# Optimization experiments

Hardware: AMD Instinct MI355X
Metric: run time of the kernel (lower is better)

The kernel has to match this reference:

```python
"""Hybrid streaming-encoder trunk: interleaved forgetting-attention / RG-LRU layers, each
wrapped in a Conformer-style macaron pair of half-step SwiGLU FFNs, pre-RMSNorm, one final RMSNorm.

Layer i uses token mixer (i mod 2): 0 -> forgetting attention (FoX), 1 -> Griffin RG-LRU block.
Inputs:  x (BATCH, SEQ, D_MODEL) float32 plus stacked per-layer / per-mixer parameters.
Output:  (BATCH, SEQ, D_MODEL).
"""
import jax, jax.numpy as jnp
from jax import lax

D_MODEL = 1024
BATCH = 2
SEQ = 8192
DEPTH = 2

N_MIXERS = 2
N_A = (DEPTH + 1) // 2
N_B = DEPTH // 2
FOX_HEADS = 16
FOX_HEAD_DIM = D_MODEL // FOX_HEADS
Q_BLOCK = 128
RNN_WIDTH = (4 * D_MODEL // 3) // 128 * 128
RNN_BLOCKS = 16
RNN_BLOCK_W = RNN_WIDTH // RNN_BLOCKS
CONV_WIDTH = 4
RG_C = 8.0
D_FF = (8 * D_MODEL // 3 + 255) // 256 * 256
RMS_EPS = 1e-6


def rmsnorm(x, g):
    xf = x.astype(jnp.float32)
    y = xf * lax.rsqrt(jnp.mean(xf * xf, axis=-1, keepdims=True) + RMS_EPS)
    return (y * g.astype(jnp.float32)).astype(x.dtype)


def swiglu(h, w_gu, w_down):
    g, u = jnp.split(h @ w_gu, 2, axis=-1)
    return (jax.nn.silu(g) * u) @ w_down


def forgetting_attention_mixer(h, w_in, b_f, w_out):
    """FoX: softmax attention with logit[t,s] += sum_{s<j<=t} log f_j, causal per frame, no RoPE."""
    B, T, _ = h.shape
    proj = h @ w_in
    q, k, v, f_logit = jnp.split(proj, [D_MODEL, 2 * D_MODEL, 3 * D_MODEL], axis=-1)
    q = q.reshape(B, T, FOX_HEADS, FOX_HEAD_DIM)
    k = k.reshape(B, T, FOX_HEADS, FOX_HEAD_DIM)
    v = v.reshape(B, T, FOX_HEADS, FOX_HEAD_DIM)
    log_f = jax.nn.log_sigmoid(f_logit.astype(jnp.float32) + b_f.astype(jnp.float32))
    F = jnp.transpose(jnp.cumsum(log_f, axis=1), (0, 2, 1))
    scale = FOX_HEAD_DIM ** -0.5
    k_pos = jnp.arange(T)

    def q_block(i):
        start = i * Q_BLOCK
        qb = lax.dynamic_slice_in_dim(q, start, Q_BLOCK, axis=1)
        Fq = lax.dynamic_slice_in_dim(F, start, Q_BLOCK, axis=2)
        s = jnp.einsum('bqhd,bkhd->bhqk', qb, k, preferred_element_type=jnp.float32) * scale
        s = s + Fq[..., :, None] - F[..., None, :]
        q_pos = start + jnp.arange(Q_BLOCK)
        s = jnp.where(k_pos[None, :] <= q_pos[:, None], s, -jnp.inf)
        p = jax.nn.softmax(s, axis=-1)
        return jnp.einsum('bhqk,bkhd->bqhd', p.astype(v.dtype), v)

    out = lax.map(q_block, jnp.arange(T // Q_BLOCK))
    out = jnp.moveaxis(out, 0, 1).reshape(B, T, D_MODEL)
    return out @ w_out


def _lru_combine(c1, c2):
    a1, b1 = c1
    a2, b2 = c2
    return a1 * a2, a2 * b1 + b2


def rglru_mixer(h, w_in, conv_w, conv_b, w_a, b_a, w_i, b_i, lam, w_out):
    """Griffin recurrent block: GeLU gate branch * (causal conv4 -> RG-LRU) branch."""
    B, T, _ = h.shape
    gate_br, rec_br = jnp.split(h @ w_in, 2, axis=-1)
    gate_br = jax.nn.gelu(gate_br)
    xp = jnp.pad(rec_br, ((0, 0), (CONV_WIDTH - 1, 0), (0, 0)))
    xc = conv_b + xp[:, 0:T] * conv_w[0]
    for j in range(1, CONV_WIDTH):
        xc = xc + xp[:, j:j + T] * conv_w[j]
    xb = xc.reshape(B, T, RNN_BLOCKS, RNN_BLOCK_W)
    r = jax.nn.sigmoid((jnp.einsum('btnc,ncd->btnd', xb, w_a).reshape(B, T, RNN_WIDTH) + b_a).astype(jnp.float32))
    gi = jax.nn.sigmoid((jnp.einsum('btnc,ncd->btnd', xb, w_i).reshape(B, T, RNN_WIDTH) + b_i).astype(jnp.float32))
    log_a = -RG_C * r * jax.nn.softplus(-lam.astype(jnp.float32))
    a = jnp.exp(log_a)
    b = jnp.sqrt(-jnp.expm1(2.0 * log_a)) * (gi * xc.astype(jnp.float32))
    _, hs = lax.associative_scan(_lru_combine, (a, b), axis=1)
    y = hs.astype(h.dtype) * gate_br
    return y @ w_out


def _normal(key, shape, fan_in):
    return jax.random.normal(key, shape, jnp.float32) * (fan_in ** -0.5)


def _gain(key, shape):
    return 1.0 + 0.05 * jax.random.normal(key, shape, jnp.float32)


def setup_inputs(seed: int = 0) -> dict:
    key = jax.random.key(seed)
    ks = jax.random.split(key, 24)
    D, R = D_MODEL, RNN_WIDTH
    a0 = jax.random.uniform(ks[20], (N_B, R), jnp.float32, 0.9, 0.999)
    s0 = a0 ** (1.0 / RG_C)
    return {
        "x": jax.random.normal(ks[0], (BATCH, SEQ, D), jnp.float32),
        "ffn1_norm": _gain(ks[1], (DEPTH, D)),
        "ffn1_w_gu": _normal(ks[2], (DEPTH, D, 2 * D_FF), D),
        "ffn1_w_down": _normal(ks[3], (DEPTH, D_FF, D), D_FF),
        "mix_norm": _gain(ks[4], (DEPTH, D)),
        "ffn2_norm": _gain(ks[5], (DEPTH, D)),
        "ffn2_w_gu": _normal(ks[6], (DEPTH, D, 2 * D_FF), D),
        "ffn2_w_down": _normal(ks[7], (DEPTH, D_FF, D), D_FF),
        "fox_w_in": _normal(ks[8], (N_A, D, 3 * D + FOX_HEADS), D),
        "fox_b_f": 2.0 + 0.5 * jax.random.normal(ks[9], (N_A, FOX_HEADS), jnp.float32),
        "fox_w_out": _normal(ks[10], (N_A, D, D), D),
        "lru_w_in": _normal(ks[11], (N_B, D, 2 * R), D),
        "lru_conv_w": _normal(ks[12], (N_B, CONV_WIDTH, R), CONV_WIDTH),
        "lru_conv_b": 0.02 * jax.random.normal(ks[13], (N_B, R), jnp.float32),
        "lru_w_a": _normal(ks[14], (N_B, RNN_BLOCKS, RNN_BLOCK_W, RNN_BLOCK_W), RNN_BLOCK_W),
        "lru_b_a": 0.02 * jax.random.normal(ks[15], (N_B, R), jnp.float32),
        "lru_w_i": _normal(ks[16], (N_B, RNN_BLOCKS, RNN_BLOCK_W, RNN_BLOCK_W), RNN_BLOCK_W),
        "lru_b_i": 0.02 * jax.random.normal(ks[17], (N_B, R), jnp.float32),
        "lru_lambda": jnp.log(s0) - jnp.log1p(-s0),
        "lru_w_out": _normal(ks[18], (N_B, R, D), R),
        "final_norm": _gain(ks[19], (D,)),
    }


def reference(x, ffn1_norm, ffn1_w_gu, ffn1_w_down, mix_norm, ffn2_norm, ffn2_w_gu, ffn2_w_down,
              fox_w_in, fox_b_f, fox_w_out, lru_w_in, lru_conv_w, lru_conv_b, lru_w_a, lru_b_a,
              lru_w_i, lru_b_i, lru_lambda, lru_w_out, final_norm):
    for i in range(DEPTH):
        x = x + 0.5 * swiglu(rmsnorm(x, ffn1_norm[i]), ffn1_w_gu[i], ffn1_w_down[i])
        h = rmsnorm(x, mix_norm[i])
        j = i // N_MIXERS
        if i % N_MIXERS == 0:
            m = forgetting_attention_mixer(h, fox_w_in[j], fox_b_f[j], fox_w_out[j])
        else:
            m = rglru_mixer(h, lru_w_in[j], lru_conv_w[j], lru_conv_b[j], lru_w_a[j], lru_b_a[j],
                            lru_w_i[j], lru_b_i[j], lru_lambda[j], lru_w_out[j])
        x = x + m
        x = x + 0.5 * swiglu(rmsnorm(x, ffn2_norm[i]), ffn2_w_gu[i], ffn2_w_down[i])
    return rmsnorm(x, final_norm)
```

## Files before the change

kernel.hip:

```cpp
#define DUP_PH -1
#define DUP_SYNC 0
#include <hip/hip_runtime.h>
#include <hip/hip_cooperative_groups.h>
#include <cstdio>
#include <cstdint>
namespace cg = cooperative_groups;
__device__ __forceinline__ int otid() { int t = (int)threadIdx.x; asm volatile("" : "+v"(t)); return t; }
__device__ __forceinline__ int osgpr(int v) { asm volatile("" : "+s"(v)); return v; }
namespace pg8 {
#define PG8_LAS __attribute__((address_space(3)))
typedef unsigned short bf16_t;
typedef short bf16x8 __attribute__((ext_vector_type(8)));
typedef float f32x4 __attribute__((ext_vector_type(4)));
typedef unsigned u32x4 __attribute__((ext_vector_type(4)));
constexpr int BM = 256, BK = 64, HALF = 128, HTB = HALF * BK * 2  , STAGE_BYTES = 8 * HTB, NXCD = 8, WGM = 8;

__host__ __device__ __forceinline__ int lds_byte(int r, int c) { const int st = (r >> 4) * 2 + (c >> 5), rr = r & 15, cc = c & 31, ob = rr * 64 + cc * 2; return st * 1024 + (ob ^ (((ob >> 9) & 1) << 5)); }
__host__ __device__ __forceinline__ void stage_rc(int b, int& R, int& C) { const int st = b / 1024, sb = b % 1024, swz = sb ^ (((sb >> 9) & 1) << 5); R = (st >> 1) * 16 + swz / 64; C = (st & 1) * 32 + (swz % 64) / 2; }
__host__ __device__ __forceinline__ int perm32(int rho) { const int n = rho >> 4, i = rho & 15; return 8 * (i >> 2) + 4 * n + (i & 3); }

struct Unit { int pm, pn; };
struct Gemm { const bf16_t* A; const bf16_t* Bt; int M, N, K; };

struct StaticOrder {
    int nM, nN, nwg, G, c;
    __host__ __device__ void init(int M, int N, int G_, int c_) { nM = M / BM; nN = N / BM; nwg = nM * nN; G = G_; c = c_; }
    __host__ __device__ bool next(int i, Unit& u) const {
        const long L = (long)i * G + c; if (L >= nwg) return false;
        int wgid = (int)L; { const int q = nwg / NXCD, r = nwg % NXCD, xcd = wgid % NXCD, off = wgid / NXCD; wgid = (xcd < r ? xcd * (q + 1) : r * (q + 1) + (xcd - r) * q) + off; }
        const int nig = WGM * nN, gid = wgid / nig, fm = gid * WGM, gsz = (nM - fm) < WGM ? (nM - fm) : WGM;
        u.pm = fm + ((wgid % nig) % gsz); u.pn = (wgid % nig) / gsz; return true;
    }
    __device__ __forceinline__ void a_ready(const Unit&) const {}
    __device__ __forceinline__ void done(const Unit&) const {}
};

__device__ __forceinline__ unsigned cvt_pk_bf16(float lo, float hi) { unsigned r; asm volatile("v_cvt_pk_bf16_f32 %0, %1, %2" : "=v"(r) : "v"(lo), "v"(hi)); return r; }
typedef float f32x2 __attribute__((ext_vector_type(2)));
__device__ __forceinline__ f32x2 gelu_pk(f32x2 v) {
    const f32x2 av = __builtin_elementwise_abs(v), d = av * 0.2316418882f + 1.0f;
// ... 30 lines not shown
    }
};

typedef unsigned u32x2 __attribute__((ext_vector_type(2)));
__device__ __forceinline__ float rstd_row(const float* ss, int row) {
    const float s = __hip_atomic_load(ss + row, __ATOMIC_RELAXED, __HIP_MEMORY_SCOPE_AGENT);
    return 1.0f / sqrtf(s * (1.0f / 1024.0f) + 1e-6f);
}
__device__ __forceinline__ float fast_sigmoid(float v) { return __builtin_amdgcn_rcpf(1.0f + __builtin_amdgcn_exp2f(-1.4426950408889634f * v)); }
struct EpiSwiGLU {
    static constexpr bool PERM = true, AFTER_DRAIN = false;
    bf16_t* H; const float* ss;
    __device__ __forceinline__ void operator()(const f32x4 (&acc)[2][2][4][2], const Unit& u, int wr, int wc, int fr, int fq) const {
        const int hc0 = u.pn * 128 + wc * 32 + 8 * fq;
#pragma unroll
        for (int ai = 0; ai < 2; ++ai)
#pragma unroll
            for (int m = 0; m < 4; ++m) { const int row = u.pm * BM + ai * HALF + wr * 64 + m * 16 + fr; const float rs = rstd_row(ss, row);
                float hv[8];
#pragma unroll
                for (int n = 0; n < 2; ++n)
#pragma unroll
                    for (int e = 0; e < 4; ++e) { const float g = acc[ai][0][m][n][e] * rs, uu = acc[ai][1][m][n][e] * rs; hv[4 * n + e] = g * fast_sigmoid(g) * uu; }
                u32x4 w; w.x = cvt_pk_bf16(hv[0], hv[1]); w.y = cvt_pk_bf16(hv[2], hv[3]); w.z = cvt_pk_bf16(hv[4], hv[5]); w.w = cvt_pk_bf16(hv[6], hv[7]);
                *(u32x4*)(H + (size_t)row * 2816 + hc0) = w; }
    }
};
struct EpiResid {
    static constexpr bool PERM = true, AFTER_DRAIN = false;
    const float* xin; float* xout; bf16_t* xb; float* ss; float alpha;
    __device__ __forceinline__ void operator()(const f32x4 (&acc)[2][2][4][2], const Unit& u, int wr, int wc, int fr, int fq) const {
        const int col0 = u.pn * BM + wc * 32 + 8 * fq;
#pragma unroll
        for (int ai = 0; ai < 2; ++ai)
#pragma unroll
            for (int m = 0; m < 4; ++m) { const int row = u.pm * BM + ai * HALF + wr * 64 + m * 16 + fr; const size_t off = (size_t)row * 1024 + col0; float s = 0.f;
                f32x4 xi[2][2];
#pragma unroll
                for (int bj = 0; bj < 2; ++bj) { xi[bj][0] = *(const f32x4*)(xin + off + bj * HALF); xi[bj][1] = *(const f32x4*)(xin + off + bj * HALF + 4); }
#pragma unroll
                for (int bj = 0; bj < 2; ++bj) { const f32x4 o0 = xi[bj][0] + acc[ai][bj][m][0] * alpha, o1 = xi[bj][1] + acc[ai][bj][m][1] * alpha;
                    *(f32x4*)(xout + off + bj * HALF) = o0; *(f32x4*)(xout + off + bj * HALF + 4) = o1;
                    s += (o0[0] * o0[0] + o0[1] * o0[1]) + (o0[2] * o0[2] + o0[3] * o0[3]) + (o1[0] * o1[0] + o1[1] * o1[1]) + (o1[2] * o1[2] + o1[3] * o1[3]);
                    u32x4 w; w.x = cvt_pk_bf16(o0[0], o0[1]); w.y = cvt_pk_bf16(o0[2], o0[3]); w.z = cvt_pk_bf16(o1[0], o1[1]); w.w = cvt_pk_bf16(o1[2], o1[3]);
                    *(u32x4*)(xb + off + bj * HALF) = w; }
                s += __shfl_xor(s, 16); s += __shfl_xor(s, 32);
                if (fq == 0) __hip_atomic_fetch_add(ss + row, s, __ATOMIC_RELAXED, __HIP_MEMORY_SCOPE_AGENT); }
    }
};
struct EpiQKV {
    static constexpr bool PERM = true, AFTER_DRAIN = false;
    bf16_t* Q; size_t split_stride; const float* ss; float scale0; float* nrm;
    __device__ __forceinline__ void operator()(const f32x4 (&acc)[2][2][4][2], const Unit& u, int wr, int wc, int fr, int fq) const {
        int colt = u.pn * BM; const int t = colt >> 10; bf16_t* base = Q + (size_t)t * split_stride; colt -= t << 10; const float sc = (t == 0) ? scale0 : 1.f;
        const int col0 = colt + wc * 32 + 8 * fq; float mx[2][2] = {{0.f, 0.f}, {0.f, 0.f}};
#pragma unroll
        for (int ai = 0; ai < 2; ++ai)
#pragma unroll
            for (int m = 0; m < 4; ++m) { const int row = u.pm * BM + ai * HALF + wr * 64 + m * 16 + fr; const float rs = rstd_row(ss, row) * sc; bf16_t* rowp = base + (size_t)row * 1024 + col0;
#pragma unroll
                for (int bj = 0; bj < 2; ++bj) { const f32x4 v0 = acc[ai][bj][m][0] * rs, v1 = acc[ai][bj][m][1] * rs;
                    { float q = (v0[0] * v0[0] + v0[1] * v0[1]) + (v0[2] * v0[2] + v0[3] * v0[3]) + (v1[0] * v1[0] + v1[1] * v1[1]) + (v1[2] * v1[2] + v1[3] * v1[3]);
                      q += __shfl_xor(q, 16); q += __shfl_xor(q, 32); mx[ai][bj] = fmaxf(mx[ai][bj], q); }
                    u32x4 w; w.x = cvt_pk_bf16(v0[0], v0[1]); w.y = cvt_pk_bf16(v0[2], v0[3]); w.z = cvt_pk_bf16(v1[0], v1[1]); w.w = cvt_pk_bf16(v1[2], v1[3]);
                    *(u32x4*)(rowp + bj * HALF) = w; } }
        if (t < 2) {
#pragma unroll
            for (int ai = 0; ai < 2; ++ai)
#pragma unroll
                for (int bj = 0; bj < 2; ++bj) { float q = mx[ai][bj]; q = fmaxf(q, __shfl_xor(q, 1)); q = fmaxf(q, __shfl_xor(q, 2)); q = fmaxf(q, __shfl_xor(q, 4)); q = fmaxf(q, __shfl_xor(q, 8));
                    const int head = (colt + bj * HALF + wc * 32) >> 6, rt = (u.pm * BM + ai * HALF + wr * 64) >> 6;
                    if (fr == 0 && fq == 0) nrm[(((size_t)t * 16 + head) * 256 + rt) * 2 + (wc & 1)] = q; } }
    }
};
__device__ __forceinline__ float gelu_tanh(float v) { const float u2 = 1.5957691216057308f * (v + 0.044715f * v * v * v); return v * fast_sigmoid(u2); }
struct EpiLruIn {
    static constexpr bool PERM = true, AFTER_DRAIN = false;
    bf16_t* GATE; bf16_t* REC; const float* ss;
    __device__ __forceinline__ void operator()(const f32x4 (&acc)[2][2][4][2], const Unit& u, int wr, int wc, int fr, int fq) const {
        const bool isg = u.pn < 5; bf16_t* base = isg ? GATE : REC; const int col0 = (isg ? u.pn : u.pn - 5) * BM + wc * 32 + 8 * fq;
#pragma unroll
        for (int ai = 0; ai < 2; ++ai)
#pragma unroll
            for (int m = 0; m < 4; ++m) { const int row = u.pm * BM + ai * HALF + wr * 64 + m * 16 + fr; const float rs = rstd_row(ss, row); bf16_t* rowp = base + (size_t)row * 1280 + col0;
#pragma unroll
                for (int bj = 0; bj < 2; ++bj) { f32x4 v0 = acc[ai][bj][m][0] * rs, v1 = acc[ai][bj][m][1] * rs;
                    if (isg) {
#pragma unroll
                        for (int e = 0; e < 4; ++e) { v0[e] = gelu_tanh(v0[e]); v1[e] = gelu_tanh(v1[e]); } }
                    u32x4 w; w.x = cvt_pk_bf16(v0[0], v0[1]); w.y = cvt_pk_bf16(v0[2], v0[3]); w.z = cvt_pk_bf16(v1[0], v1[1]); w.w = cvt_pk_bf16(v1[2], v1[3]);
                    *(u32x4*)(rowp + bj * HALF) = w; } }
    }
};
template <class Epi, class Sched, bool ALIGN_EPI = false, bool SP2 = false>
__device__ __forceinline__ void gemm_phase(PG8_LAS unsigned char* lds, const Gemm g, const Sched& S, const Epi& E) {
    const int tid = otid(), wid = __builtin_amdgcn_readfirstlane(tid >> 6), lane = tid & 63, wr = wid >> 2, wc = wid & 3, fr = lane & 15, fq = lane >> 4;
    const int K = g.K, nt = K / BK;
    unsigned voffA[2], voffB[2];
#pragma unroll
    for (int i = 0; i < 2; ++i) { int R, C; stage_rc(tid * 16 + i * 8192, R, C); const int Rb = Epi::PERM ? ((R & ~31) + perm32(R & 31)) : R;
        voffA[i] = (unsigned)(R * K + C) * 2u; voffB[i] = (unsigned)(Rb * K + C) * 2u; }
    const size_t kstep = (size_t)(BK * 2);
    const size_t hstep = (size_t)HALF * K * 2;
// ... 332 lines not shown
    #pragma unroll
    for(int i=0;i<4;++i){const int row=i*8+(lane>>3),ch=lane&7; const u32x4 v=*(const u32x4*)(stg+row*64+ch*8); ATTN_STORE16(Ow+(long)row*DM+ch*8,v);} }
  asm volatile("s_waitcnt lgkmcnt(0)\n\ts_barrier":::"memory");
  #undef DMA_K
  #undef BIAS_LD
  #undef BSUB4
  #undef BSUBALL
  #undef DMA_V
  #undef CMASK
  #undef START
  #undef RESC
  #undef ROT
}
constexpr int ATTN_LDS_BYTES=LDS_BYTES;
#undef SBAR
#undef WAIT_BAR
}
#define GAS __attribute__((address_space(1)))
#define LAS __attribute__((address_space(3)))
typedef unsigned short bf16;
typedef unsigned v4u __attribute__((ext_vector_type(4)));
typedef float f32x4 __attribute__((ext_vector_type(4)));
typedef float f32x2 __attribute__((ext_vector_type(2)));
typedef short bf16x8 __attribute__((ext_vector_type(8)));
constexpr int NWAVES = 8;
constexpr int M = 16384, D = 1024, T = 8192, FF = 2816, NGU = 5632, R = 1280, NH = 16, NQKV = 3072, NFOX = 3088;
constexpr size_t MiB = 1u << 20;
constexpr size_t WS_SS = 0;
constexpr size_t WS_LOGF = 1 * MiB;
constexpr size_t WS_LSUM = 2 * MiB;
constexpr size_t WS_WF = 5 * MiB;
constexpr size_t WS_WLG = 5 * MiB + 512 * 1024;
constexpr size_t WS_NRM = 6 * MiB + 65536;
constexpr size_t WS_SP = 6 * MiB;
constexpr size_t WS_WGU = 8 * MiB, WGU_BYTES = 11 * MiB;
constexpr size_t WS_WD = 52 * MiB, WD_BYTES = 5 * MiB + 512 * 1024;
constexpr size_t WS_WQKV = 74 * MiB, WS_WO = 80 * MiB, WS_WLIN = 82 * MiB, WS_WLOUT = 87 * MiB;
constexpr size_t WS_XB = 90 * MiB;
constexpr size_t WS_BIG = 122 * MiB;
constexpr size_t WS_END = 218 * MiB;
constexpr int LDS_BYTES = 147456;
constexpr float LOG2E = 1.4426950408889634f;

__device__ __forceinline__ unsigned f2bf(float f) { unsigned u = __builtin_bit_cast(unsigned, f); return (u + 0x7fffu + ((u >> 16) & 1u)) >> 16; }
__device__ __forceinline__ unsigned pk2(float lo, float hi) { return f2bf(lo) | (f2bf(hi) << 16); }
__device__ __forceinline__ float bf2f(unsigned short b) { return __builtin_bit_cast(float, (unsigned)b << 16); }
__device__ __forceinline__ float wave_sum(float v) {
#pragma unroll
    for (int o = 1; o < 64; o <<= 1) v += __shfl_xor(v, o);
    return v;
}

#define XB_TMO      128
#define XB_XCNT(j)  (256  + 64 * (j))
#define XB_XSUB(j)  (1280 + 64 * (j))
#define XB_XGEN(j)  (2304 + 64 * (j))
#define XB_TOP      3328
#define XB_TOPGEN   3392
#define XCD_BAR_WORDS 3456
#define XB_SPIN_CAP (1u << 18)

__device__ __forceinline__ unsigned xb_ld(unsigned* p)              { return __hip_atomic_load(p, __ATOMIC_RELAXED, __HIP_MEMORY_SCOPE_AGENT); }
__device__ __forceinline__ unsigned xb_add(unsigned* p, unsigned v) { return __hip_atomic_fetch_add(p, v, __ATOMIC_RELAXED, __HIP_MEMORY_SCOPE_AGENT); }
__device__ __forceinline__ unsigned xb_xcc_id() { return (unsigned)__builtin_amdgcn_s_getreg((3 << 11) | 20) & 0xFu; }
#define XB_SPIN(cond, bar) do { unsigned _sp = 0; while (cond) { __builtin_amdgcn_s_sleep(1); \
    if ((++_sp & 255u) == 0u) { if (xb_ld(&(bar)[XB_TMO])) break; if (_sp > XB_SPIN_CAP) { atomicAdd(&(bar)[XB_TMO], 1u); break; } } } } while (0)

struct XcdBarrier {
    unsigned* bar; unsigned x;
    volatile LAS unsigned* st;
};

__device__ __forceinline__ XcdBarrier xcd_barrier_post(unsigned* bar, volatile LAS unsigned* st) {
    XcdBarrier b; b.bar = bar; b.x = xb_xcc_id(); b.st = st;
    if (threadIdx.x == 0) (void)xb_add(&bar[XB_XCNT(b.x)], 1u);
    return b;
}
__device__ __forceinline__ void xcd_barrier_complete(unsigned* bar, unsigned x, unsigned& nloc, unsigned& nx) {
    const unsigned G = gridDim.x * gridDim.y * gridDim.z;
    unsigned sum, cnt, mine, sp = 0u;
    for (;;) {
        sum = 0u; cnt = 0u; mine = 0u;
// ... 207 lines not shown
        int it = gw;
        if (it < NITEMS) { TR_DECODE(it, W, gn, WT, ldw, K, nblk, gu, r); TR_LOAD(cur, W, ldw, nblk, r); }
        while (it < NITEMS) {
            const int itn = it + NGW; const float* Wn = nullptr; const float* gnn = nullptr; bf16* WTn = nullptr; int ldwn = 0, Kn = 0, nblkn = 1, gun = 0, rn = 0; f32x4 nxt[8];
            if (itn < NITEMS) { TR_DECODE(itn, Wn, gnn, WTn, ldwn, Kn, nblkn, gun, rn); TR_LOAD(nxt, Wn, ldwn, nblkn, rn); }
            const int kb = r / nblk, nb = r - kb * nblk, k0 = 64 * kb, n0 = 32 * nb;
#pragma unroll
            for (int i = 0; i < 8; ++i) { const int kk = 8 * i + (lane >> 3); const float g = gn ? gn[k0 + kk] : 1.0f; LAS float* sp_ = scr + kk * 33 + 4 * (lane & 7);
                sp_[0] = cur[i][0] * g; sp_[1] = cur[i][1] * g; sp_[2] = cur[i][2] * g; sp_[3] = cur[i][3] * g; }
            asm volatile("s_waitcnt lgkmcnt(0)" ::: "memory");
            int row0 = n0;
            if (gu) { const int c = (n0 < FF) ? n0 : n0 - FF; row0 = 256 * (c >> 7) + (c & 127) + ((n0 < FF) ? 0 : 128); }
            const int c8 = lane & 7;
#pragma unroll
            for (int j = 0; j < 4; ++j) { const int n = (lane >> 3) + 8 * j; const LAS float* s_ = scr + (8 * c8) * 33 + n;
                v4u o; o.x = pg8::cvt_pk_bf16(s_[0 * 33], s_[1 * 33]); o.y = pg8::cvt_pk_bf16(s_[2 * 33], s_[3 * 33]); o.z = pg8::cvt_pk_bf16(s_[4 * 33], s_[5 * 33]); o.w = pg8::cvt_pk_bf16(s_[6 * 33], s_[7 * 33]);
                *(v4u*)(WT + (size_t)(row0 + n) * K + k0 + 8 * c8) = o; }
            asm volatile("s_waitcnt lgkmcnt(0)" ::: "memory");
            it = itn; W = Wn; gn = gnn; WT = WTn; ldw = ldwn; K = Kn; nblk = nblkn; gu = gun; r = rn;
#pragma unroll
            for (int i = 0; i < 8; ++i) cur[i] = nxt[i];
        }
    }
#undef TR_DECODE
#undef TR_LOAD
    const int gt = vcu * 512 + tid, NGT = G * 512;
    { bf16* wf = (bf16*)(ws + WS_WF);
        for (int i = gt; i < NH * D; i += NGT) { const int h = i >> 10, k = i & 1023; wf[i] = (bf16)f2bf(args.in[I_MIXN][k] * args.in[I_FOXIN][(size_t)k * NFOX + NQKV + h]); } }
    { bf16* wg = (bf16*)(ws + WS_WLG);
        for (int i = gt; i < 16 * 160 * 96; i += NGT) { const int k = i % 96, dd = (i / 96) % 160, n = i / (96 * 160); float v = 0.f;
            if (k < 80) v = (dd < 80) ? args.in[I_LWA][((size_t)n * 80 + k) * 80 + dd] : args.in[I_LWI][((size_t)n * 80 + k) * 80 + (dd - 80)];
            wg[i] = (bf16)f2bf(v); } }
    { float* sp = (float*)(ws + WS_SP); for (int i = gt; i < R; i += NGT) sp[i] = log1pf(expf(-args.in[I_LLAM][i])); }
    { float* ss = (float*)(ws + WS_SS); for (int i = gt; i < 7 * M; i += NGT) ss[M + i] = 0.f; }
    { float* ss0 = (float*)(ws + WS_SS); bf16* xb = (bf16*)(ws + WS_XB); const float* x = args.in[I_X];
        for (int m = gw; m < M; m += NGW) { const f32x4* xr = (const f32x4*)(x + (size_t)m * D) + lane; f32x4 v[4]; float s = 0.f;
#pragma unroll
            for (int j = 0; j < 4; ++j) { v[j] = xr[64 * j]; s += (v[j].x * v[j].x + v[j].y * v[j].y) + (v[j].z * v[j].z + v[j].w * v[j].w); }
            s = wave_sum(s); if (lane == 0) ss0[m] = s;
            unsigned long long* o8 = (unsigned long long*)(xb + (size_t)m * D) + lane;
#pragma unroll
            for (int j = 0; j < 4; ++j) o8[64 * j] = (unsigned long long)pk2(v[j].x, v[j].y) | ((unsigned long long)pk2(v[j].z, v[j].w) << 32); } }
}

__device__ __forceinline__ void flogit_phase(const Args& args, int vcu, int G, int tid) {
    const int lane = tid & 63, wave = __builtin_amdgcn_readfirstlane(tid >> 6), fr = lane & 15, fq = lane >> 4;
    unsigned char* ws = args.ws; const bf16* xb = (const bf16*)(ws + WS_XB); const bf16* wf = (const bf16*)(ws + WS_WF); const float* ss = (const float*)(ws + WS_SS) + 1 * M; float* logf_ = (float*)(ws + WS_LOGF);
    const int gw = vcu * NWAVES + wave, NGW = G * NWAVES;
    for (int grp = gw; grp < M / 16; grp += NGW) { const int row0 = grp * 16;
        const bf16* xa = xb + (size_t)(row0 + fr) * D + 8 * fq; const bf16* wb = wf + (size_t)fr * D + 8 * fq; f32x4 acc = (f32x4){0.f, 0.f, 0.f, 0.f};
#pragma unroll 8
        for (int kk = 0; kk < 32; ++kk) { const bf16x8 xf = *(const bf16x8*)(xa + 32 * kk), wv = *(const bf16x8*)(wb + 32 * kk); acc = __builtin_amdgcn_mfma_f32_16x16x32_bf16(wv, xf, acc, 0, 0, 0); }
        const int row = row0 + fr, b = row >> 13, t = row & (T - 1); const float rs = pg8::rstd_row(ss, row);
#pragma unroll
        for (int e = 0; e < 4; ++e) { const int h = 4 * fq + e; const float z = acc[e] * rs + args.in[I_FOXBF][h];
            const float lf = fminf(z, 0.f) - log1pf(expf(-fabsf(z))); logf_[(size_t)(b * NH + h) * T + t] = lf * LOG2E; } }
}

__device__ __forceinline__ void attn_cumsum(const float* lf, LAS float* Gl, LAS float* wsum, int tid) {
    const int lane = tid & 63, wave = tid >> 6; f32x4 v[4];
#pragma unroll
    for (int j = 0; j < 4; ++j) v[j] = *(const f32x4*)(lf + tid * 16 + 4 * j);
    float run = 0.f;
#pragma unroll
    for (int j = 0; j < 4; ++j) { run += v[j].x; v[j].x = run; run += v[j].y; v[j].y = run; run += v[j].z; v[j].z = run; run += v[j].w; v[j].w = run; }
    float incl = run;
#pragma unroll
    for (int o = 1; o < 64; o <<= 1) { const float nb = __shfl_up(incl, o); if (lane >= o) incl += nb; }
    if (lane == 63) wsum[wave] = incl;
    __syncthreads();
    float base = incl - run;
    for (int w = 0; w < wave; ++w) base += wsum[w];
#pragma unroll
    for (int j = 0; j < 4; ++j) *(LAS f32x4*)(Gl + tid * 16 + 4 * j) = v[j] + base;
    __syncthreads();
}

constexpr int N_PHASES = 17;
#ifndef ONLY_KIND
#define ONLY_KIND -1
#endif
#define KON(k) (ONLY_KIND < 0 || ONLY_KIND == (k))
#ifndef DUP_PH
#define DUP_PH -1
#endif
#ifndef DUP_SYNC
#define DUP_SYNC 0
#endif
__global__ void __launch_bounds__(NWAVES * 64, 2) fwd_megakernel(Args args) {
    extern __shared__ __attribute__((aligned(16))) unsigned char lds_raw[];
    LAS unsigned char* lds = (LAS unsigned char*)lds_raw;
    cg::grid_group grid = cg::this_grid();
    if (threadIdx.x < 16) ((LAS unsigned*)(lds + MISC_OFF))[threadIdx.x] = 0u;
    __syncthreads();
    XcdBarrier xbar = xcd_barrier_post((unsigned*)(args.ws + WS_BAR), (volatile LAS unsigned*)(lds + MISC_OFF));
    unsigned char* ws = args.ws;
    float* ssb = (float*)(ws + WS_SS); bf16* XB = (bf16*)(ws + WS_XB);
    bf16* HB = (bf16*)(ws + WS_BIG); bf16* QB_ = (bf16*)(ws + WS_BIG); bf16* KB = (bf16*)(ws + WS_BIG + 32 * MiB); bf16* VB = (bf16*)(ws + WS_BIG + 64 * MiB);
    bf16* GATE = (bf16*)(ws + WS_BIG); bf16* REC = (bf16*)(ws + WS_BIG + 40 * MiB);
    for (int pp = args.ph_lo; pp < args.ph_hi; ++pp) {
        int ph = pp; bool dummy = false;
        if (DUP_PH >= 0) { dummy = (pp == DUP_PH); ph = (pp <= DUP_PH) ? pp : pp - 1; }
        const int tid = otid(), G = osgpr((int)gridDim.x), bx = osgpr((int)blockIdx.x);
        const int vcu = (G % 8 == 0) ? (bx % 8) * (G / 8) + bx / 8 : bx;
        int kind = 0, f = 0, ssi = 0; const bf16* A = XB; const bf16* Bt = nullptr; int K = D; const float* xin = args.out; float alpha = 1.f;
        switch (ph) {
            case 0: kind = 0; break;
            case 1: kind = 1; f = 0; ssi = 0; break;
            case 2: kind = 2; A = HB; Bt = (const bf16*)(ws + WS_WD + 0 * WD_BYTES); K = FF; xin = args.in[I_X]; alpha = 0.5f; ssi = 1; break;
            case 3: kind = 3; break;
            case 4: kind = 4; break;
            case 5: kind = 2; A = QB_; Bt = (const bf16*)(ws + WS_WO); K = D; alpha = 1.f; ssi = 2; break;
            case 6: kind = 1; f = 1; ssi = 2; break;
            case 7: kind = 2; A = HB; Bt = (const bf16*)(ws + WS_WD + 1 * WD_BYTES); K = FF; alpha = 0.5f; ssi = 3; break;
            case 8: kind = 1; f = 2; ssi = 3; break;
            case 9: kind = 2; A = HB; Bt = (const bf16*)(ws + WS_WD + 2 * WD_BYTES); K = FF; alpha = 0.5f; ssi = 4; break;
            case 10: kind = 5; break;
            case 11: kind = 6; break;
            case 12: kind = 7; break;
            case 13: kind = 2; A = GATE; Bt = (const bf16*)(ws + WS_WLOUT); K = R; alpha = 1.f; ssi = 5; break;
            case 14: kind = 1; f = 3; ssi = 5; break;
            case 15: kind = 2; A = HB; Bt = (const bf16*)(ws + WS_WD + 3 * WD_BYTES); K = FF; alpha = 0.5f; ssi = 6; break;
            default: kind = 8; break;
        }
        if (dummy) { alpha = 0.f; if (kind == 2) ssi = 7; }
        bf16* const OB = dummy ? (bf16*)(ws + 218 * MiB) : QB_; bf16* const YB = dummy ? REC : GATE;
        if (KON(0) && kind == 0) { p0_prologue(lds, args, vcu, G, tid); }
        else if (KON(1) && kind == 1) { pg8::EpiSwiGLU E{HB, ssb + (size_t)ssi * M}; run_gemm(lds, XB, (const bf16*)(ws + WS_WGU + f * WGU_BYTES), NGU, D, E); }
        else if (KON(2) && kind == 2) { pg8::EpiResid E{xin, args.out, XB, ssb + (size_t)ssi * M, alpha}; run_gemm(lds, A, Bt, D, K, E); }
        else if (KON(3) && kind == 3) { pg8::EpiQKV E{QB_, (size_t)M * D, ssb + 1 * M, attn_body::C2, (float*)(ws + WS_NRM)}; run_gemm(lds, XB, (const bf16*)(ws + WS_WQKV), NQKV, D, E); flogit_phase(args, vcu, G, tid); }
        else if (KON(4) && kind == 4) {
            LAS float* Gl = (LAS float*)(lds + 86016); LAS float* wsum = (LAS float*)(lds + 86016 + 32768); LAS unsigned* tsw = (LAS unsigned*)(lds + 86016 + 32768 + 64);
            for (int item = vcu; item < 256; item += G) { const int bh = item >> 3, s = item & 7;
                attn_cumsum((const float*)(ws + WS_LOGF) + (size_t)bh * T, Gl, wsum, tid);
                for (int i = 0; i < 4; ++i) { const int qb = (i == 0) ? s : (i == 1) ? 15 - s : (i == 2) ? 16 + s : 31 - s;
                    const int hd = bh & 15, bb = bh >> 4, NTu = 4 * qb + 4, q0 = 256 * qb; const float* nq = (const float*)(ws + WS_NRM) + ((size_t)hd * 256 + bb * 128) * 2; const float* nk = nq + (size_t)16 * 256 * 2;
                    if (tid == 0) tsw[0] = (unsigned)(NTu - 4);
                    __syncthreads();
                    if (tid < 128 && tid < NTu - 4) { float qn2 = 0.f;
#pragma unroll
                        for (int r4 = 0; r4 < 4; ++r4) qn2 = fmaxf(qn2, nq[(4 * qb + r4) * 2] + nq[(4 * qb + r4) * 2 + 1]);
                        const float kn2 = nk[tid * 2] + nk[tid * 2 + 1]; const float bound = 1.01f * sqrtf(qn2 * kn2) + Gl[q0] - Gl[64 * tid + 63];
                        if (!(bound < -190.f)) atomicMin((unsigned*)tsw, (unsigned)tid); }
                    __syncthreads();
                    const int tstart = __builtin_amdgcn_readfirstlane((int)tsw[0]) & ~1;
                    attn_body::attn_unit<8>(bh >> 4, bh & 15, qb, (const attn_body::bf16*)QB_, (const attn_body::bf16*)KB, (const attn_body::bf16*)VB, (attn_body::bf16*)OB, (char*)lds_raw, (attn_body::lds_fptr)Gl, tstart); }
                __syncthreads(); }
        }
        else if (KON(5) && kind == 5) { pg8::EpiLruIn E{GATE, REC, ssb + 4 * M}; run_gemm(lds, XB, (const bf16*)(ws + WS_WLIN), 2 * R, D, E); }
        else if (KON(6) && kind == 6) { lru_passA(lds, args, vcu, G, tid); }
        else if (KON(7) && kind == 7) { lru_passB(lds, args, vcu, G, tid, YB); }
        else if (KON(8)) { const int lane = tid & 63, wave = tid >> 6, gw = vcu * NWAVES + wave, NGW = G * NWAVES; const float* ss = ssb + 6 * M; const f32x4* gn = (const f32x4*)args.in[I_FINN] + lane;
            for (int m = gw; m < M; m += NGW) { const float rs = pg8::rstd_row(ss, m); f32x4* xr = (f32x4*)(args.out + (size_t)m * D) + lane;
#pragma unroll
                for (int j = 0; j < 4; ++j) { const f32x4 v = xr[64 * j]; xr[64 * j] = v * rs * gn[64 * j]; } } }
        if (pp + 1 < args.ph_hi) { if (pp == args.ph_lo) grid.sync(); else xcd_barrier(xbar); if (DUP_SYNC) xcd_barrier(xbar); }
    }
}

#ifndef MK_PER_PHASE_LAUNCH
#define MK_PER_PHASE_LAUNCH 0
#endif
extern "C" void kernel_launch(void* const* d_in, const int* in_sizes, int n_in, void* d_out, int out_size, void* d_ws, size_t ws_size, hipStream_t stream) {
    static int grid = 0;
    if (grid == 0) {
        if (n_in != 21 || in_sizes[0] != M * D || out_size != M * D || ws_size < WS_END) { fprintf(stderr, "kernel_launch: unexpected shapes (n_in %d, in0 %d, out %d, ws %zu); nothing launched\n", n_in, n_in > 0 ? in_sizes[0] : -1, out_size, ws_size); grid = -1; return; }
        int dev = 0, cus = 0, per_cu = 0;
        if (hipGetDevice(&dev) != hipSuccess || hipDeviceGetAttribute(&cus, hipDeviceAttributeMultiprocessorCount, dev) != hipSuccess) { grid = -1; return; }
        if (hipFuncSetAttribute((const void*)fwd_megakernel, hipFuncAttributeMaxDynamicSharedMemorySize, LDS_BYTES) != hipSuccess) { fprintf(stderr, "kernel_launch: hipFuncSetAttribute failed\n"); grid = -1; return; }
        if (hipOccupancyMaxActiveBlocksPerMultiprocessor(&per_cu, (const void*)fwd_megakernel, NWAVES * 64, LDS_BYTES) != hipSuccess || per_cu < 1) { fprintf(stderr, "kernel_launch: occupancy query says %d blocks per CU\n", per_cu); per_cu = 1; }
        (void)hipGetLastError();
        grid = cus * per_cu;
        if (grid != 256) fprintf(stderr, "kernel_launch: grid %d (this kernel's static unit orders assume 256 workgroups)\n", grid);
    }
    if (grid < 0) return;
    Args a{};
    for (int i = 0; i < 21; ++i) a.in[i] = (const float*)d_in[i];
    a.out = (float*)d_out; a.ws = (unsigned char*)d_ws;
// ... 11 lines not shown
```

Measured before the change: 1.938 ms.

## Cost-balanced attention scheduling using per-head forget-gate sums, plus epilogue load hoisting

The flogit phase now also accumulates a per-(batch,head) sum of log forget gates. The attention phase uses that sum to estimate each head's effective causal window and cost, then hands workgroups to heads in proportion to cost. Query blocks are dealt to a head's workgroups in serpentine order, and all skip-start bounds are computed up front. The residual epilogue issues all xin loads before computing, and shuffles are replaced with ds_bpermute wrappers. Attention output goes to a separate buffer so it does not alias QB. This risks imbalance if the heuristic is wrong, assumes the grid size is at least 32, and needs extra workspace.

```diff
diff --git a/kernel.hip b/kernel.hip
--- a/kernel.hip
+++ b/kernel.hip
@@ -6,6 +6,10 @@
 #include <cstdint>
 namespace cg = cooperative_groups;
 __device__ __forceinline__ int otid() { int t = (int)threadIdx.x; asm volatile("" : "+v"(t)); return t; }
+__device__ __forceinline__ float shx(float v, int o, int lane) { return __builtin_bit_cast(float, __builtin_amdgcn_ds_bpermute((lane ^ o) << 2, __builtin_bit_cast(int, v))); }
+__device__ __forceinline__ int shxi(int v, int o, int lane) { return __builtin_amdgcn_ds_bpermute((lane ^ o) << 2, v); }
+__device__ __forceinline__ float shup(float v, int o, int lane) { return __builtin_bit_cast(float, __builtin_amdgcn_ds_bpermute((lane - o) << 2, __builtin_bit_cast(int, v))); }
+__device__ __forceinline__ int shupi(int v, int o, int lane) { return __builtin_amdgcn_ds_bpermute((lane - o) << 2, v); }
 __device__ __forceinline__ int osgpr(int v) { asm volatile("" : "+s"(v)); return v; }
 namespace pg8 {
 #define PG8_LAS __attribute__((address_space(3)))
@@ -102,20 +106,24 @@
     __device__ __forceinline__ void operator()(const f32x4 (&acc)[2][2][4][2], const Unit& u, int wr, int wc, int fr, int fq) const {
         const int col0 = u.pn * BM + wc * 32 + 8 * fq;
 #pragma unroll
-        for (int ai = 0; ai < 2; ++ai)
+        for (int ai = 0; ai < 2; ++ai) {
+            f32x4 xi[4][2][2];
+#pragma unroll
+            for (int m = 0; m < 4; ++m) { const size_t off = (size_t)(u.pm * BM + ai * HALF + wr * 64 + m * 16 + fr) * 1024 + col0;
+#pragma unroll
+                for (int bj = 0; bj < 2; ++bj) { xi[m][bj][0] = *(const f32x4*)(xin + off + bj * HALF); xi[m][bj][1] = *(const f32x4*)(xin + off + bj * HALF + 4); } }
+            asm volatile("" ::: "memory");
 #pragma unroll
             for (int m = 0; m < 4; ++m) { const int row = u.pm * BM + ai * HALF + wr * 64 + m * 16 + fr; const size_t off = (size_t)row * 1024 + col0; float s = 0.f;
-                f32x4 xi[2][2];
-#pragma unroll
-                for (int bj = 0; bj < 2; ++bj) { xi[bj][0] = *(const f32x4*)(xin + off + bj * HALF); xi[bj][1] = *(const f32x4*)(xin + off + bj * HALF + 4); }
-#pragma unroll
-                for (int bj = 0; bj < 2; ++bj) { const f32x4 o0 = xi[bj][0] + acc[ai][bj][m][0] * alpha, o1 = xi[bj][1] + acc[ai][bj][m][1] * alpha;
+#pragma unroll
+                for (int bj = 0; bj < 2; ++bj) { const f32x4 o0 = xi[m][bj][0] + acc[ai][bj][m][0] * alpha, o1 = xi[m][bj][1] + acc[ai][bj][m][1] * alpha;
                     *(f32x4*)(xout + off + bj * HALF) = o0; *(f32x4*)(xout + off + bj * HALF + 4) = o1;
                     s += (o0[0] * o0[0] + o0[1] * o0[1]) + (o0[2] * o0[2] + o0[3] * o0[3]) + (o1[0] * o1[0] + o1[1] * o1[1]) + (o1[2] * o1[2] + o1[3] * o1[3]);
                     u32x4 w; w.x = cvt_pk_bf16(o0[0], o0[1]); w.y = cvt_pk_bf16(o0[2], o0[3]); w.z = cvt_pk_bf16(o1[0], o1[1]); w.w = cvt_pk_bf16(o1[2], o1[3]);
                     *(u32x4*)(xb + off + bj * HALF) = w; }
-                s += __shfl_xor(s, 16); s += __shfl_xor(s, 32);
+                s += shx(s, 16, (fr | (fq << 4))); s += shx(s, 32, (fr | (fq << 4)));
                 if (fq == 0) __hip_atomic_fetch_add(ss + row, s, __ATOMIC_RELAXED, __HIP_MEMORY_SCOPE_AGENT); }
+            asm volatile("" ::: "memory"); }
     }
 };
 struct EpiQKV {
@@ -131,14 +139,14 @@
 #pragma unroll
                 for (int bj = 0; bj < 2; ++bj) { const f32x4 v0 = acc[ai][bj][m][0] * rs, v1 = acc[ai][bj][m][1] * rs;
                     { float q = (v0[0] * v0[0] + v0[1] * v0[1]) + (v0[2] * v0[2] + v0[3] * v0[3]) + (v1[0] * v1[0] + v1[1] * v1[1]) + (v1[2] * v1[2] + v1[3] * v1[3]);
-                      q += __shfl_xor(q, 16); q += __shfl_xor(q, 32); mx[ai][bj] = fmaxf(mx[ai][bj], q); }
+                      q += shx(q, 16, (fr | (fq << 4))); q += shx(q, 32, (fr | (fq << 4))); mx[ai][bj] = fmaxf(mx[ai][bj], q); }
                     u32x4 w; w.x = cvt_pk_bf16(v0[0], v0[1]); w.y = cvt_pk_bf16(v0[2], v0[3]); w.z = cvt_pk_bf16(v1[0], v1[1]); w.w = cvt_pk_bf16(v1[2], v1[3]);
                     *(u32x4*)(rowp + bj * HALF) = w; } }
         if (t < 2) {
 #pragma unroll
             for (int ai = 0; ai < 2; ++ai)
 #pragma unroll
-                for (int bj = 0; bj < 2; ++bj) { float q = mx[ai][bj]; q = fmaxf(q, __shfl_xor(q, 1)); q = fmaxf(q, __shfl_xor(q, 2)); q = fmaxf(q, __shfl_xor(q, 4)); q = fmaxf(q, __shfl_xor(q, 8));
+                for (int bj = 0; bj < 2; ++bj) { float q = mx[ai][bj]; q = fmaxf(q, shx(q, 1, (fr | (fq << 4)))); q = fmaxf(q, shx(q, 2, (fr | (fq << 4)))); q = fmaxf(q, shx(q, 4, (fr | (fq << 4)))); q = fmaxf(q, shx(q, 8, (fr | (fq << 4))));
                     const int head = (colt + bj * HALF + wc * 32) >> 6, rt = (u.pm * BM + ai * HALF + wr * 64) >> 6;
                     if (fr == 0 && fq == 0) nrm[(((size_t)t * 16 + head) * 256 + rt) * 2 + (wc & 1)] = q; } }
     }
@@ -537,22 +545,23 @@
 constexpr size_t WS_WF = 5 * MiB;
 constexpr size_t WS_WLG = 5 * MiB + 512 * 1024;
 constexpr size_t WS_NRM = 6 * MiB + 65536;
+constexpr size_t WS_FS = 6 * MiB + 131072;
 constexpr size_t WS_SP = 6 * MiB;
 constexpr size_t WS_WGU = 8 * MiB, WGU_BYTES = 11 * MiB;
 constexpr size_t WS_WD = 52 * MiB, WD_BYTES = 5 * MiB + 512 * 1024;
 constexpr size_t WS_WQKV = 74 * MiB, WS_WO = 80 * MiB, WS_WLIN = 82 * MiB, WS_WLOUT = 87 * MiB;
 constexpr size_t WS_XB = 90 * MiB;
 constexpr size_t WS_BIG = 122 * MiB;
-constexpr size_t WS_END = 218 * MiB;
+constexpr size_t WS_END = 250 * MiB;
 constexpr int LDS_BYTES = 147456;
 constexpr float LOG2E = 1.4426950408889634f;
 
 __device__ __forceinline__ unsigned f2bf(float f) { unsigned u = __builtin_bit_cast(unsigned, f); return (u + 0x7fffu + ((u >> 16) & 1u)) >> 16; }
 __device__ __forceinline__ unsigned pk2(float lo, float hi) { return f2bf(lo) | (f2bf(hi) << 16); }
 __device__ __forceinline__ float bf2f(unsigned short b) { return __builtin_bit_cast(float, (unsigned)b << 16); }
-__device__ __forceinline__ float wave_sum(float v) {
-#pragma unroll
-    for (int o = 1; o < 64; o <<= 1) v += __shfl_xor(v, o);
+__device__ __forceinline__ float wave_sum(float v, int lane) {
+#pragma unroll
+    for (int o = 1; o < 64; o <<= 1) v += shx(v, o, lane);
     return v;
 }
 
@@ -826,12 +835,12 @@
             if (k < 80) v = (dd < 80) ? args.in[I_LWA][((size_t)n * 80 + k) * 80 + dd] : args.in[I_LWI][((size_t)n * 80 + k) * 80 + (dd - 80)];
             wg[i] = (bf16)f2bf(v); } }
     { float* sp = (float*)(ws + WS_SP); for (int i = gt; i < R; i += NGT) sp[i] = log1pf(expf(-args.in[I_LLAM][i])); }
-    { float* ss = (float*)(ws + WS_SS); for (int i = gt; i < 7 * M; i += NGT) ss[M + i] = 0.f; }
+    { float* ss = (float*)(ws + WS_SS); for (int i = gt; i < 7 * M; i += NGT) ss[M + i] = 0.f; if (gt < 32) ((float*)(ws + WS_FS))[gt] = 0.f; }
     { float* ss0 = (float*)(ws + WS_SS); bf16* xb = (bf16*)(ws + WS_XB); const float* x = args.in[I_X];
         for (int m = gw; m < M; m += NGW) { const f32x4* xr = (const f32x4*)(x + (size_t)m * D) + lane; f32x4 v[4]; float s = 0.f;
 #pragma unroll
             for (int j = 0; j < 4; ++j) { v[j] = xr[64 * j]; s += (v[j].x * v[j].x + v[j].y * v[j].y) + (v[j].z * v[j].z + v[j].w * v[j].w); }
-            s = wave_sum(s); if (lane == 0) ss0[m] = s;
+            s = wave_sum(s, lane); if (lane == 0) ss0[m] = s;
             unsigned long long* o8 = (unsigned long long*)(xb + (size_t)m * D) + lane;
 #pragma unroll
             for (int j = 0; j < 4; ++j) o8[64 * j] = (unsigned long long)pk2(v[j].x, v[j].y) | ((unsigned long long)pk2(v[j].z, v[j].w) << 32); } }
@@ -848,7 +857,9 @@
         const int row = row0 + fr, b = row >> 13, t = row & (T - 1); const float rs = pg8::rstd_row(ss, row);
 #pragma unroll
         for (int e = 0; e < 4; ++e) { const int h = 4 * fq + e; const float z = acc[e] * rs + args.in[I_FOXBF][h];
-            const float lf = fminf(z, 0.f) - log1pf(expf(-fabsf(z))); logf_[(size_t)(b * NH + h) * T + t] = lf * LOG2E; } }
+            const float lf = (fminf(z, 0.f) - log1pf(expf(-fabsf(z)))) * LOG2E; logf_[(size_t)(b * NH + h) * T + t] = lf;
+            float sr = lf; sr += shx(sr, 1, lane); sr += shx(sr, 2, lane); sr += shx(sr, 4, lane); sr += shx(sr, 8, lane);
+            if (fr == 0) __hip_atomic_fetch_add((float*)(ws + WS_FS) + b * NH + h, sr, __ATOMIC_RELAXED, __HIP_MEMORY_SCOPE_AGENT); } }
 }
 
 __device__ __forceinline__ void attn_cumsum(const float* lf, LAS float* Gl, LAS float* wsum, int tid) {
@@ -860,7 +871,7 @@
     for (int j = 0; j < 4; ++j) { run += v[j].x; v[j].x = run; run += v[j].y; v[j].y = run; run += v[j].z; v[j].z = run; run += v[j].w; v[j].w = run; }
     float incl = run;
 #pragma unroll
-    for (int o = 1; o < 64; o <<= 1) { const float nb = __shfl_up(incl, o); if (lane >= o) incl += nb; }
+    for (int o = 1; o < 64; o <<= 1) { const float nb = shup(incl, o, lane); if (lane >= o) incl += nb; }
     if (lane == 63) wsum[wave] = incl;
     __syncthreads();
     float base = incl - run;
@@ -904,7 +915,7 @@
             case 2: kind = 2; A = HB; Bt = (const bf16*)(ws + WS_WD + 0 * WD_BYTES); K = FF; xin = args.in[I_X]; alpha = 0.5f; ssi = 1; break;
             case 3: kind = 3; break;
             case 4: kind = 4; break;
-            case 5: kind = 2; A = QB_; Bt = (const bf16*)(ws + WS_WO); K = D; alpha = 1.f; ssi = 2; break;
+            case 5: kind = 2; A = (const bf16*)(ws + 218 * MiB); Bt = (const bf16*)(ws + WS_WO); K = D; alpha = 1.f; ssi = 2; break;
             case 6: kind = 1; f = 1; ssi = 2; break;
             case 7: kind = 2; A = HB; Bt = (const bf16*)(ws + WS_WD + 1 * WD_BYTES); K = FF; alpha = 0.5f; ssi = 3; break;
             case 8: kind = 1; f = 2; ssi = 3; break;
@@ -918,26 +929,43 @@
             default: kind = 8; break;
         }
         if (dummy) { alpha = 0.f; if (kind == 2) ssi = 7; }
-        bf16* const OB = dummy ? (bf16*)(ws + 218 * MiB) : QB_; bf16* const YB = dummy ? REC : GATE;
+        bf16* const OB = (bf16*)(ws + 218 * MiB);     bf16* const YB = dummy ? REC : GATE;
         if (KON(0) && kind == 0) { p0_prologue(lds, args, vcu, G, tid); }
         else if (KON(1) && kind == 1) { pg8::EpiSwiGLU E{HB, ssb + (size_t)ssi * M}; run_gemm(lds, XB, (const bf16*)(ws + WS_WGU + f * WGU_BYTES), NGU, D, E); }
         else if (KON(2) && kind == 2) { pg8::EpiResid E{xin, args.out, XB, ssb + (size_t)ssi * M, alpha}; run_gemm(lds, A, Bt, D, K, E); }
         else if (KON(3) && kind == 3) { pg8::EpiQKV E{QB_, (size_t)M * D, ssb + 1 * M, attn_body::C2, (float*)(ws + WS_NRM)}; run_gemm(lds, XB, (const bf16*)(ws + WS_WQKV), NQKV, D, E); flogit_phase(args, vcu, G, tid); }
         else if (KON(4) && kind == 4) {
             LAS float* Gl = (LAS float*)(lds + 86016); LAS float* wsum = (LAS float*)(lds + 86016 + 32768); LAS unsigned* tsw = (LAS unsigned*)(lds + 86016 + 32768 + 64);
-            for (int item = vcu; item < 256; item += G) { const int bh = item >> 3, s = item & 7;
+            LAS int* sch = (LAS int*)(lds + 86016 + 32768 + 256);
+            if (tid < 64) { const int l = tid & 31;
+                const float fs = __hip_atomic_load((const float*)(ws + WS_FS) + l, __ATOMIC_RELAXED, __HIP_MEMORY_SCOPE_AGENT);
+                const float avg = fmaxf(-fs * (1.0f / 8192.0f), 1e-3f); const int W = (int)fminf(128.f, ceilf(230.f / (64.f * avg)));
+                int cost = 0; for (int qb = 0; qb < 32; ++qb) cost += min(4 * qb + 4, W + 5) + 8;
+                int tot = cost; for (int o = 1; o < 32; o <<= 1) tot += shxi(tot, o, tid);
+                int n = max(1, (int)(((long)cost * G) / tot)); int sumn = n; for (int o = 1; o < 32; o <<= 1) sumn += shxi(sumn, o, tid);
+                for (int guard = 0; guard < 512 && sumn != G; ++guard) {
+                    if (sumn < G) { const float load = (float)cost / (float)n; float m = load; for (int o = 1; o < 32; o <<= 1) m = fmaxf(m, shx(m, o, tid));
+                        const int arg = __builtin_ctzll(__ballot(load == m)); if (l == arg) ++n; ++sumn; }
+                    else { const float load = (n > 1) ? (float)cost / (float)(n - 1) : 3.0e38f; float m = load; for (int o = 1; o < 32; o <<= 1) m = fminf(m, shx(m, o, tid));
+                        const int arg = __builtin_ctzll(__ballot(load == m)); if (l == arg) --n; --sumn; } }
+                int start = n; for (int o = 1; o < 32; o <<= 1) { const int v = shupi(start, o, tid); if (l >= o) start += v; }
+                start -= n;
+                if (tid < 32 && vcu >= start && vcu < start + n) { sch[0] = l; sch[1] = vcu - start; sch[2] = n; } }
+            __syncthreads();
+            { const int bh = __builtin_amdgcn_readfirstlane(sch[0]), widx = __builtin_amdgcn_readfirstlane(sch[1]), nwg = __builtin_amdgcn_readfirstlane(sch[2]);
                 attn_cumsum((const float*)(ws + WS_LOGF) + (size_t)bh * T, Gl, wsum, tid);
-                for (int i = 0; i < 4; ++i) { const int qb = (i == 0) ? s : (i == 1) ? 15 - s : (i == 2) ? 16 + s : 31 - s;
-                    const int hd = bh & 15, bb = bh >> 4, NTu = 4 * qb + 4, q0 = 256 * qb; const float* nq = (const float*)(ws + WS_NRM) + ((size_t)hd * 256 + bb * 128) * 2; const float* nk = nq + (size_t)16 * 256 * 2;
-                    if (tid == 0) tsw[0] = (unsigned)(NTu - 4);
+                { const int hd = bh & 15, bb = bh >> 4; const float* nq = (const float*)(ws + WS_NRM) + ((size_t)hd * 256 + bb * 128) * 2; const float* nk = nq + (size_t)16 * 256 * 2;
+                    if (tid < 32) tsw[tid] = (unsigned)(4 * tid);
                     __syncthreads();
-                    if (tid < 128 && tid < NTu - 4) { float qn2 = 0.f;
-#pragma unroll
-                        for (int r4 = 0; r4 < 4; ++r4) qn2 = fmaxf(qn2, nq[(4 * qb + r4) * 2] + nq[(4 * qb + r4) * 2 + 1]);
-                        const float kn2 = nk[tid * 2] + nk[tid * 2 + 1]; const float bound = 1.01f * sqrtf(qn2 * kn2) + Gl[q0] - Gl[64 * tid + 63];
-                        if (!(bound < -190.f)) atomicMin((unsigned*)tsw, (unsigned)tid); }
-                    __syncthreads();
-                    const int tstart = __builtin_amdgcn_readfirstlane((int)tsw[0]) & ~1;
+                    if (tid < 128) { const float kn2 = nk[tid * 2] + nk[tid * 2 + 1], gend = Gl[64 * tid + 63];
+                        for (int qb = (tid >> 2) + 1; qb < 32; ++qb) { float qn2 = 0.f;
+#pragma unroll
+                            for (int r4 = 0; r4 < 4; ++r4) qn2 = fmaxf(qn2, nq[(4 * qb + r4) * 2] + nq[(4 * qb + r4) * 2 + 1]);
+                            const float bound = 1.01f * sqrtf(qn2 * kn2) + Gl[256 * qb] - gend;
+                            if (!(bound < -190.f)) atomicMin((unsigned*)tsw + qb, (unsigned)tid); } }
+                    __syncthreads(); }
+                for (int qb = 31; qb >= 0; --qb) { const int p = 31 - qb, r = p / nwg, pos = p - r * nwg, owner = (r & 1) ? nwg - 1 - pos : pos; if (owner != widx) continue;
+                    const int tstart = __builtin_amdgcn_readfirstlane((int)tsw[qb]) & ~1;
                     attn_body::attn_unit<8>(bh >> 4, bh & 15, qb, (const attn_body::bf16*)QB_, (const attn_body::bf16*)KB, (const attn_body::bf16*)VB, (attn_body::bf16*)OB, (char*)lds_raw, (attn_body::lds_fptr)Gl, tstart); }
                 __syncthreads(); }
         }
```

Result: no change. 1.908 ms (-1.5%).
